# Kernel tuning notes

Hardware: AMD Instinct MI355X
Metric: run time of the kernel (lower is better)

## Reference

```python
"""Hybrid streaming-encoder trunk: DEPTH layers of parallel head groups (Hymba-style).

Each layer: h = RMSNorm(x); one combined input projection h @ w_in whose columns are
partitioned among three head groups:
  A  HGRN2 gated linear recurrence with state expansion (6 heads, 128x128 state per head)
  B  chunked band attention with learned clipped relative-position bias (5 heads)
  C  multi-scale retention, chunkwise-recurrent form (5 heads)
Every group also owns a SiLU gate path of its own width (Mamba-style widening).
Group outputs * silu(gate) are concatenated (768 + 640 + 640 = 2048) and sent through
one output projection, added to the residual. A final RMSNorm closes the trunk.
All mixers are chunk-causal with CHUNK = 64 frames.

Inputs:  x (BATCH, SEQ, D_MODEL) float32 plus per-layer parameters.
Output:  (BATCH, SEQ, D_MODEL).
"""
import jax, jax.numpy as jnp
from jax import lax

D_MODEL = 2048
BATCH = 2
SEQ = 16384
DEPTH = 2

CHUNK = 64
EPS = 1e-6
NEG_INF = -1e30

A_HEADS = 6
A_DK = 128
A_DV = 128
A_QF = A_HEADS * A_DK
A_WIDTH = A_HEADS * A_DV

B_HEADS = 5
B_DH = 128
B_WIDTH = B_HEADS * B_DH
B_PREV_CHUNKS = 8
B_BAND = B_PREV_CHUNKS + 1
REL_CLIP = 128

C_HEADS = 5
C_DK = 64
C_DV = 128
C_QK = C_HEADS * C_DK
C_WIDTH = C_HEADS * C_DV
ROPE_BASE = 10000.0

D_MIX = A_WIDTH + B_WIDTH + C_WIDTH
SPLIT_SIZES = (A_QF, A_QF, A_WIDTH, A_WIDTH,
               B_WIDTH, B_WIDTH, B_WIDTH, B_WIDTH,
               C_QK, C_QK, C_WIDTH, C_WIDTH)
D_IN = 2 * A_QF + 2 * A_WIDTH + 4 * B_WIDTH + 2 * C_QK + 2 * C_WIDTH


def rmsnorm(x, gain):
    x32 = x.astype(jnp.float32)
    y = x32 * lax.rsqrt(jnp.mean(x32 * x32, axis=-1, keepdims=True) + EPS)
    return (y * gain.astype(jnp.float32)).astype(x.dtype)


def split_columns(t):
    parts, start = [], 0
    for size in SPLIT_SIZES:
        parts.append(t[..., start:start + size])
        start += size
    return parts


def hgrn2_group(q, f_logit, i, lb, gain):
    """HGRN2: f = lb + (1-lb) sigmoid(W_f x), k = 1 - f, S_t = diag(f_t) S_{t-1} + k_t i_t^T,
    o_t = S_t^T silu(q_t) / sqrt(dk); per-head RMSNorm. Chunkwise: intra-chunk pairwise decay,
    inter-chunk state carried by lax.scan over chunks.
    q, f_logit: (B,S,A_QF); i: (B,S,A_WIDTH); lb: (A_QF,); gain: (A_DV,). Returns (B,S,A_WIDTH) f32."""
    f32 = jnp.float32
    bsz, s, _ = q.shape
    n = s // CHUNK
    lb = lb.astype(f32)
    z = f_logit.astype(f32)
    log_f = jnp.logaddexp(jnp.log(lb), jnp.log1p(-lb) + jax.nn.log_sigmoid(z))
    k = (1.0 - lb) * jax.nn.sigmoid(-z)
    q = jax.nn.silu(q.astype(f32)) * (A_DK ** -0.5)

    def to_chunks(t, d):
        return t.reshape(bsz, n, CHUNK, A_HEADS, d).transpose(1, 0, 3, 2, 4)

    qc, kc, gc = to_chunks(q, A_DK), to_chunks(k, A_DK), to_chunks(log_f, A_DK)
    vc = to_chunks(i.astype(f32), A_DV)
    causal = jnp.tril(jnp.ones((CHUNK, CHUNK), dtype=bool))

    def step(state, inp):
        qn, kn, vn, gn = inp
        b = jnp.cumsum(gn, axis=2)
        b_last = b[:, :, -1:, :]
        o_inter = jnp.einsum('bhtk,bhkv->bhtv', qn * jnp.exp(b), state)
        diff = b[:, :, :, None, :] - b[:, :, None, :, :]
        decay = jnp.exp(jnp.where(causal[:, :, None], diff, -jnp.inf))
        scores = jnp.einsum('bhtsk,bhsk->bhts', qn[:, :, :, None, :] * decay, kn)
        o = o_inter + jnp.einsum('bhts,bhsv->bhtv', scores, vn)
        new_state = (jnp.exp(b_last[:, :, 0, :])[..., None] * state
                     + jnp.einsum('bhsk,bhsv->bhkv', kn * jnp.exp(b_last - b), vn))
        return new_state, o

    s0 = jnp.zeros((bsz, A_HEADS, A_DK, A_DV), f32)
    _, o = lax.scan(step, s0, (qc, kc, vc, gc))
    o = o * lax.rsqrt(jnp.mean(o * o, axis=-1, keepdims=True) + EPS) * gain.astype(f32)
    return o.transpose(1, 0, 3, 2, 4).reshape(bsz, s, A_WIDTH)


def band_attention_group(q, k, v, rel_bias):
    """Chunked attention: each chunk's queries attend to the gathered band of its own chunk and
    the previous 8 chunks (9*64 keys), plus a learned per-head bias on clipped relative distance.
    q,k,v: (B,S,B_WIDTH); rel_bias: (B_HEADS, 2*REL_CLIP+1). Returns (B,S,B_WIDTH) f32."""
    f32 = jnp.float32
    bsz, s, _ = q.shape
    n = s // CHUNK

    def to_chunks(t):
        return t.reshape(bsz, n, CHUNK, B_HEADS, B_DH).transpose(0, 3, 1, 2, 4)

    qc, kc, vc = to_chunks(q), to_chunks(k), to_chunks(v)
    pad = ((0, 0), (0, 0), (B_PREV_CHUNKS, 0), (0, 0), (0, 0))
    band_idx = jnp.arange(n)[:, None] + jnp.arange(B_BAND)[None, :]
    k_band = jnp.pad(kc, pad)[:, :, band_idx].reshape(bsz, B_HEADS, n, B_BAND * CHUNK, B_DH)
    v_band = jnp.pad(vc, pad)[:, :, band_idx].reshape(bsz, B_HEADS, n, B_BAND * CHUNK, B_DH)

    q_pos = jnp.arange(CHUNK)
    k_pos = jnp.arange(B_BAND * CHUNK) - B_PREV_CHUNKS * CHUNK
    rel = q_pos[:, None] - k_pos[None, :]
    bias = rel_bias[:, jnp.clip(rel, -REL_CLIP, REL_CLIP) + REL_CLIP].astype(f32)
    valid = (jnp.arange(n)[:, None] + jnp.arange(B_BAND * CHUNK)[None, :] // CHUNK) >= B_PREV_CHUNKS

    scores = jnp.einsum('bhnqd,bhnkd->bhnqk', qc, k_band, preferred_element_type=f32)
    scores = scores * (B_DH ** -0.5) + bias[None, :, None]
    scores = jnp.where(valid[None, None, :, None, :], scores, NEG_INF)
    p = jax.nn.softmax(scores, axis=-1)
    o = jnp.einsum('bhnqk,bhnkd->bhnqd', p.astype(v_band.dtype), v_band, preferred_element_type=f32)
    return o.transpose(0, 2, 3, 1, 4).reshape(bsz, s, B_WIDTH)


def apply_rotary(t, cos, sin):
    t1, t2 = t[..., :C_DK // 2], t[..., C_DK // 2:]
    c, s = cos[None, :, None, :], sin[None, :, None, :]
    return jnp.concatenate([t1 * c - t2 * s, t1 * s + t2 * c], axis=-1)


def retention_group(q, k, v, cos, sin):
    """RetNet multi-scale retention, chunkwise-recurrent form, gamma_h = 1 - 2^(-5-h).
    q,k: (B,S,C_QK); v: (B,S,C_WIDTH). Returns (B,S,C_WIDTH) f32 after per-head RMSNorm."""
    f32 = jnp.float32
    bsz, s, _ = q.shape
    n = s // CHUNK
    q = apply_rotary(q.astype(f32).reshape(bsz, s, C_HEADS, C_DK), cos, sin)
    k = apply_rotary(k.astype(f32).reshape(bsz, s, C_HEADS, C_DK), cos, sin) * (C_DK ** -0.5)

    def to_chunks(t, d):
        return t.reshape(bsz, n, CHUNK, C_HEADS, d).transpose(0, 3, 1, 2, 4)

    qc, kc = to_chunks(q, C_DK), to_chunks(k, C_DK)
    vc = to_chunks(v.astype(f32).reshape(bsz, s, C_HEADS, C_DV), C_DV)

    log_gamma = jnp.log1p(-jnp.exp2(-5.0 - jnp.arange(C_HEADS, dtype=f32)))
    pos = jnp.arange(CHUNK, dtype=f32)
    rel = pos[:, None] - pos[None, :]
    decay_mask = jnp.where(rel >= 0, jnp.exp(log_gamma[:, None, None] * jnp.maximum(rel, 0.0)), 0.0)

    scores = jnp.einsum('bhnik,bhnjk->bhnij', qc, kc) * decay_mask[None, :, None]
    o_intra = jnp.einsum('bhnij,bhnjv->bhniv', scores, vc)

    k_dec = kc * jnp.exp(log_gamma[:, None] * (CHUNK - 1 - pos)[None, :])[None, :, None, :, None]
    d_state = jnp.einsum('bhnjk,bhnjv->bhnkv', k_dec, vc)
    chunk_decay = jnp.exp(log_gamma * CHUNK)[None, :, None, None]

    def step(state, ds):
        return chunk_decay * state + ds, state

    s0 = jnp.zeros((bsz, C_HEADS, C_DK, C_DV), f32)
    _, prev_state = lax.scan(step, s0, d_state.transpose(2, 0, 1, 3, 4))
    prev_state = prev_state.transpose(1, 2, 0, 3, 4)
    q_dec = qc * jnp.exp(log_gamma[:, None] * (pos + 1.0)[None, :])[None, :, None, :, None]
    o = o_intra + jnp.einsum('bhnik,bhnkv->bhniv', q_dec, prev_state)
    o = o * lax.rsqrt(jnp.mean(o * o, axis=-1, keepdims=True) + EPS)
    return o.transpose(0, 2, 3, 1, 4).reshape(bsz, s, C_WIDTH)


def hybrid_layer(x, w_in, norm_gain, lb, hgrn_gain, rel_bias, w_out, cos, sin):
    h = rmsnorm(x, norm_gain)
    proj = jnp.einsum('bsd,de->bse', h, w_in)
    aq, af, ai, ag, bq, bk, bv, bg, cq, ck, cv, cg = split_columns(proj)
    ya = hgrn2_group(aq, af, ai, lb, hgrn_gain).astype(x.dtype) * jax.nn.silu(ag)
    yb = band_attention_group(bq, bk, bv, rel_bias).astype(x.dtype) * jax.nn.silu(bg)
    yc = retention_group(cq, ck, cv, cos, sin).astype(x.dtype) * jax.nn.silu(cg)
    y = jnp.concatenate([ya, yb, yc], axis=-1)
    return x + jnp.einsum('bse,ed->bsd', y, w_out)


def setup_inputs(seed: int = 0) -> dict:
    key = jax.random.key(seed)
    ks = jax.random.split(key, 8)
    x = jax.random.normal(ks[0], (BATCH, SEQ, D_MODEL), jnp.float32)
    w_in = jax.random.normal(ks[1], (DEPTH, D_MODEL, D_IN), jnp.float32) * D_MODEL ** -0.5
    norm_gain = 1.0 + 0.05 * jax.random.normal(ks[2], (DEPTH, D_MODEL), jnp.float32)
    lb_logits = 0.5 * jax.random.normal(ks[3], (DEPTH, A_QF), jnp.float32)
    hgrn_norm_gain = 1.0 + 0.05 * jax.random.normal(ks[4], (DEPTH, A_DV), jnp.float32)
    rel_bias = 0.1 * jax.random.normal(ks[5], (DEPTH, B_HEADS, 2 * REL_CLIP + 1), jnp.float32)
    w_out = jax.random.normal(ks[6], (DEPTH, D_MIX, D_MODEL), jnp.float32) * D_MIX ** -0.5
    final_gain = 1.0 + 0.05 * jax.random.normal(ks[7], (D_MODEL,), jnp.float32)
    return {"x": x, "w_in": w_in, "norm_gain": norm_gain, "lb_logits": lb_logits,
            "hgrn_norm_gain": hgrn_norm_gain, "rel_bias": rel_bias, "w_out": w_out,
            "final_gain": final_gain}


def reference(x, w_in, norm_gain, lb_logits, hgrn_norm_gain, rel_bias, w_out, final_gain):
    s = x.shape[1]
    lb_all = jnp.cumsum(jax.nn.softmax(lb_logits.astype(jnp.float32), axis=0), axis=0)
    lb_all = lb_all - lb_all[0:1]
    inv_freq = ROPE_BASE ** (-jnp.linspace(0.0, 1.0, C_DK // 2, dtype=jnp.float32))
    ang = jnp.arange(s, dtype=jnp.float32)[:, None] * inv_freq[None, :]
    cos, sin = jnp.cos(ang), jnp.sin(ang)
    for layer in range(DEPTH):
        x = hybrid_layer(x, w_in[layer], norm_gain[layer], lb_all[layer], hgrn_norm_gain[layer],
                         rel_bias[layer], w_out[layer], cos, sin)
    return rmsnorm(x, final_gain)
```

## Files before the change

kernel.hip:

```cpp
#include <hip/hip_runtime.h>
#include <hip/hip_cooperative_groups.h>
#include <cstdio>
namespace cg = cooperative_groups;

#define LAS __attribute__((address_space(3)))
typedef unsigned short bf16_t;
typedef short bf16x8 __attribute__((ext_vector_type(8)));
typedef short s16x4 __attribute__((ext_vector_type(4)));
typedef float f32x4 __attribute__((ext_vector_type(4)));
typedef float f32x2 __attribute__((ext_vector_type(2)));
typedef unsigned u32x4 __attribute__((ext_vector_type(4)));
typedef unsigned u32x2 __attribute__((ext_vector_type(2)));

constexpr int NTOK = 32768, SEQ = 16384, DM = 2048, NCHB = 256  , NCH = 512;
constexpr int LDP = 7680;
constexpr int DIN = 7552;
constexpr int AQ = 0, AF = 768, AI = 1536, AG = 2304, BQ = 3072, BKC = 3712, BV = 4352, BG = 4992, CQ = 5632, CK = 5952, CV = 6272, CG = 6912;
constexpr int YA = 0, YB = 768, YC = 1408;
constexpr float EPSN = 1e-6f;

constexpr size_t WS_WIN = 0;
constexpr size_t WS_WOUT = WS_WIN + (size_t)2 * LDP * DM * 2;
constexpr size_t WS_H = WS_WOUT + (size_t)2 * DM * DM * 2;
constexpr size_t WS_PROJ = WS_H + (size_t)NTOK * DM * 2;
constexpr size_t WS_STA = WS_PROJ + (size_t)NTOK * LDP * 2;
constexpr size_t WS_STC = WS_STA + (size_t)NCH * 6 * 128 * 128 * 2;
constexpr size_t WS_DEC = WS_STC + (size_t)NCH * 5 * 128 * 64 * 2;
constexpr size_t WS_CS = WS_DEC + (size_t)NCH * 6 * 128 * 4;
constexpr size_t WS_END = WS_CS + (size_t)SEQ * 32 * 8;
constexpr size_t WS_BARB = 16384;
constexpr size_t WS_D1 = WS_END + WS_BARB;
constexpr size_t WS_TOTAL = WS_D1 + (size_t)NTOK * DM * 2;

struct Params {
    const float *x, *w_in, *norm_gain, *lb_logits, *hg_gain, *rel_bias, *w_out, *final_gain;
    float* out; unsigned char* ws;
    int ph_lo, ph_hi;
};

__device__ __forceinline__ const bf16_t* pjp(const bf16_t* proj, int tcol, int W, int h, size_t tok) { return proj + (size_t)tcol * NTOK + ((size_t)h * NTOK + tok) * W; }
typedef __bf16 bf16x2_t __attribute__((ext_vector_type(2)));
__device__ __forceinline__ unsigned cvt_pk_bf16(float lo, float hi) { const f32x2 f = {lo, hi}; const bf16x2_t v = __builtin_convertvector(f, bf16x2_t); return __builtin_bit_cast(unsigned, v); }
__device__ __forceinline__ bf16_t f2bf(float v) { return (bf16_t)(cvt_pk_bf16(v, 0.f) & 0xffffu); }
__device__ __forceinline__ float bf2f(bf16_t u) { return __uint_as_float((unsigned)u << 16); }
__device__ __forceinline__ float bflo(unsigned u) { return __uint_as_float(u << 16); }
__device__ __forceinline__ float bfhi(unsigned u) { return __uint_as_float(u & 0xffff0000u); }
__device__ __forceinline__ float wave_sum(float v) {
#pragma unroll
    for (int o = 1; o < 64; o <<= 1) v += __shfl_xor(v, o);
    return v;
}
__device__ __forceinline__ float rcp_f(float v) { return __builtin_amdgcn_rcpf(v); }
__device__ __forceinline__ float silu_f(float v) { return v * rcp_f(1.f + __expf(-v)); }

__device__ __forceinline__ unsigned off_b(unsigned row, unsigned ch) { return 256u * row + 16u * (ch ^ (((row & 3u) << 2) | ((row >> 2) & 3u))); }
__device__ __forceinline__ bf16x8 row_frag(LAS unsigned char* tile, int rb, int s, int lane) {
    return *(const LAS bf16x8*)(tile + off_b((unsigned)((lane & 15) + 16 * rb), (unsigned)(4 * s + (lane >> 4))));
}
template <bool PERM>
__device__ __forceinline__ bf16x8 tr_frag(LAS unsigned char* tile, int c, int ks, int lane) {
    const unsigned g = lane >> 4, q = (lane & 15) >> 2, p = lane & 3;
    const unsigned r0 = 32u * ks + (PERM ? 4u * g : 8u * g) + q, r1 = r0 + (PERM ? 16u : 4u);
    const unsigned ch = 2u * c + (p >> 1), sub = 8u * (p & 1);
    const s16x4 a = __builtin_amdgcn_ds_read_tr16_b64_v4i16((LAS s16x4*)(tile + off_b(r0, ch) + sub));
    const s16x4 b = __builtin_amdgcn_ds_read_tr16_b64_v4i16((LAS s16x4*)(tile + off_b(r1, ch) + sub));
// ... 183 lines not shown
#undef PG8_WAIT_L
#undef PG8_BAR
#undef PG8_SCHED
}
}

#define LDS_WAIT() asm volatile("s_waitcnt lgkmcnt(0)" ::: "memory")
__device__ __forceinline__ void p0_transpose_item(const float* W, int K, int N, bf16_t* WT, LAS float* scr, int item, int lane, bool stream = false) {
    const int nblk = N / 32, kb = item / nblk, nb = item % nblk, k0 = 64 * kb, n0 = 32 * nb;
#pragma unroll 8
    for (int i = 0; i < 32; ++i) { const int kk = 2 * i + (lane >> 5); scr[kk * 33 + (lane & 31)] = W[(size_t)(k0 + kk) * N + n0 + (lane & 31)]; }
    LDS_WAIT(); asm volatile("" ::: "memory");
    const int c = lane & 7;
#pragma unroll
    for (int j = 0; j < 4; ++j) { const int n = (lane >> 3) + 8 * j; const LAS float* s = scr + (8 * c) * 33 + n;
        u32x4 o; o.x = cvt_pk_bf16(s[0 * 33], s[1 * 33]); o.y = cvt_pk_bf16(s[2 * 33], s[3 * 33]); o.z = cvt_pk_bf16(s[4 * 33], s[5 * 33]); o.w = cvt_pk_bf16(s[6 * 33], s[7 * 33]);
        if (stream) __builtin_nontemporal_store(o, (u32x4*)(WT + (size_t)(n0 + n) * K + k0 + 8 * c)); else *(u32x4*)(WT + (size_t)(n0 + n) * K + k0 + 8 * c) = o; }
    LDS_WAIT(); asm volatile("" ::: "memory");
}
template <bool FINAL>
__device__ __forceinline__ void norm_row(int row, const float* src, const bf16_t* d1, const bf16_t* d2, const f32x4 (&gv)[8], bf16_t* dsth, float* dstf, int lane, bf16_t* xb = nullptr) {
    const float* xr = src + (size_t)row * DM;
    f32x4 v[8]; float ss = 0.f;
#pragma unroll
    for (int j = 0; j < 8; ++j) v[j] = *(const f32x4*)(xr + 4 * (lane + 64 * j));
    if (d1) {
#pragma unroll
        for (int j = 0; j < 8; ++j) { const u32x2 a = *(const u32x2*)(d1 + (size_t)row * DM + 4 * (lane + 64 * j));
            v[j][0] += bflo(a.x); v[j][1] += bfhi(a.x); v[j][2] += bflo(a.y); v[j][3] += bfhi(a.y); } }
    if (d2) {
#pragma unroll
        for (int j = 0; j < 8; ++j) { const u32x2 a = *(const u32x2*)(d2 + (size_t)row * DM + 4 * (lane + 64 * j));
            v[j][0] += bflo(a.x); v[j][1] += bfhi(a.x); v[j][2] += bflo(a.y); v[j][3] += bfhi(a.y); } }
    if (xb) {
#pragma unroll
        for (int j = 0; j < 8; ++j) { u32x2 w; w.x = cvt_pk_bf16(v[j][0], v[j][1]); w.y = cvt_pk_bf16(v[j][2], v[j][3]); *(u32x2*)(xb + (size_t)row * DM + 4 * (lane + 64 * j)) = w; } }
#pragma unroll
    for (int j = 0; j < 8; ++j) ss += (v[j][0] * v[j][0] + v[j][1] * v[j][1]) + (v[j][2] * v[j][2] + v[j][3] * v[j][3]);
    const float r = rsqrtf(wave_sum(ss) * (1.f / DM) + EPSN);
#pragma unroll
    for (int j = 0; j < 8; ++j) { const f32x4 o = v[j] * r * gv[j];
        if (FINAL) __builtin_nontemporal_store(o, (f32x4*)(dstf + (size_t)row * DM + 4 * (lane + 64 * j)));
        else { u32x2 w; w.x = cvt_pk_bf16(o[0], o[1]); w.y = cvt_pk_bf16(o[2], o[3]); *(u32x2*)(dsth + (size_t)row * DM + 4 * (lane + 64 * j)) = w; } }
}
__device__ __forceinline__ void phase_final(const bf16_t* a, const bf16_t* b, const float* gain, float* dst, int tid) {
    const int wave = tid >> 6, lane = tid & 63;
    f32x4 gv[8];
#pragma unroll
    for (int j = 0; j < 8; ++j) gv[j] = *(const f32x4*)(gain + 4 * (lane + 64 * j));
    for (int row = blockIdx.x * 8 + wave; row < NTOK; row += gridDim.x * 8) {
        f32x4 v[8]; float ss = 0.f;
#pragma unroll
        for (int j = 0; j < 8; ++j) { const u32x2 p = *(const u32x2*)(a + (size_t)row * DM + 4 * (lane + 64 * j)), q = *(const u32x2*)(b + (size_t)row * DM + 4 * (lane + 64 * j));
            v[j][0] = bflo(p.x) + bflo(q.x); v[j][1] = bfhi(p.x) + bfhi(q.x); v[j][2] = bflo(p.y) + bflo(q.y); v[j][3] = bfhi(p.y) + bfhi(q.y);
            ss += (v[j][0] * v[j][0] + v[j][1] * v[j][1]) + (v[j][2] * v[j][2] + v[j][3] * v[j][3]); }
        const float r = rsqrtf(wave_sum(ss) * (1.f / DM) + EPSN);
#pragma unroll
        for (int j = 0; j < 8; ++j) __builtin_nontemporal_store(v[j] * r * gv[j], (f32x4*)(dst + (size_t)row * DM + 4 * (lane + 64 * j)));
    }
}
template <bool FINAL>
__device__ __forceinline__ void phase_norm(const float* src, const bf16_t* d1, const bf16_t* d2, const float* gain, bf16_t* dsth, float* dstf, int tid, bf16_t* xb = nullptr) {
    const int wave = tid >> 6, lane = tid & 63;
    f32x4 gv[8];
#pragma unroll
    for (int j = 0; j < 8; ++j) gv[j] = *(const f32x4*)(gain + 4 * (lane + 64 * j));
    for (int row = blockIdx.x * 8 + wave; row < NTOK; row += gridDim.x * 8) norm_row<FINAL>(row, src, d1, d2, gv, dsth, dstf, lane, xb);
}

__device__ __forceinline__ void phase_prep(const Params& P, LAS unsigned char* lds, int tid) {
    const int wave = tid >> 6, lane = tid & 63;
    LAS float* scr = (LAS float*)(lds + wave * 8704);
    const int gw = blockIdx.x * 8 + wave, NGW = gridDim.x * 8;
    constexpr int I_IN = (DM / 64) * (DIN / 32), I_OUT = (DM / 64) * (DM / 32);
    bf16_t* win = (bf16_t*)(P.ws + WS_WIN); bf16_t* wout = (bf16_t*)(P.ws + WS_WOUT);
    static_assert(2 * (I_IN + I_OUT) == 256 * 75 && NTOK == 256 * 128, "interleave pattern");
    f32x4 gv[8];
#pragma unroll
    for (int j = 0; j < 8; ++j) gv[j] = *(const f32x4*)(P.norm_gain + 4 * (lane + 64 * j));
    for (int u = gw; u < 256 * 203; u += NGW) {
        const int q = u / 203, rr = u % 203;
        if (rr >= 75) { norm_row<false>(q * 128 + (rr - 75), P.x, nullptr, nullptr, gv, (bf16_t*)(P.ws + WS_H), nullptr, lane); continue; }
        int r = q * 75 + rr;
        if (r < 2 * I_IN) { const int l = r / I_IN; r -= l * I_IN; p0_transpose_item(P.w_in + (size_t)l * DM * DIN, DM, DIN, win + (size_t)l * LDP * DM, scr, r, lane, l != 0); }
        else { r -= 2 * I_IN; const int l = r / I_OUT; r -= l * I_OUT; p0_transpose_item(P.w_out + (size_t)l * DM * DM, DM, DM, wout + (size_t)l * DM * DM, scr, r, lane, l != 0); }
    }
    const int gt = blockIdx.x * 512 + tid, NT = gridDim.x * 512;
    for (int i = gt; i < 2 * 32768; i += NT) { const int l = i >> 15, c = i & 32767; *(u32x4*)(win + (size_t)l * LDP * DM + (size_t)DIN * DM + (size_t)c * 8) = (u32x4){0u, 0u, 0u, 0u}; }
    float2* cs = (float2*)(P.ws + WS_CS);
    for (int i = gt; i < SEQ * 32; i += NT) { const int pos = i >> 5, f = i & 31;
        const float inv = exp2f(-(float)f * (13.287712379549449f / 31.0f));
        const float ang = (float)pos * inv;
        double rev = (double)ang * 0.15915494309189535; rev -= floor(rev);
        const float fr = (float)rev;
        cs[i] = make_float2(__builtin_amdgcn_cosf(fr), __builtin_amdgcn_sinf(fr)); }
}

constexpr int L_T0 = 0, L_T1 = 16384, L_T2 = 32768, L_T3 = 49152, L_T4 = 65536, L_AUX = 98304;

template <int DK>
__device__ __forceinline__ void ds_core(LAS unsigned char* kd, LAS unsigned char* vt, bf16_t* ST, int w, int lane) {
    const int g = lane >> 4, c15 = lane & 15;
    constexpr int NVB = (DK == 128) ? 8 : 4;
    const int kb = (DK == 128) ? w : (w & 3), vb0 = (DK == 128) ? 0 : 4 * (w >> 2);
    const unsigned ka = tr_addr<false>(lane, kb), ka1 = tr_addr_n1(lane, kb);
    bf16x8 a[2], vf[2][NVB];
#pragma unroll
    for (int ks = 0; ks < 2; ++ks) { a[ks] = tr_frag_n(kd, ka, ka1, ks);
#pragma unroll
        for (int i = 0; i < NVB; ++i) vf[ks][i] = tr_frag_n(vt, tr_addr<false>(lane, vb0 + i), tr_addr_n1(lane, vb0 + i), ks); }
    f32x4 acc[NVB];
#pragma unroll
    for (int i = 0; i < NVB; ++i) acc[i] = (f32x4){0.f, 0.f, 0.f, 0.f};
    __builtin_amdgcn_s_setprio(1);
#pragma unroll
    for (int ks = 0; ks < 2; ++ks)
#pragma unroll
        for (int i = 0; i < NVB; ++i) acc[i] = mfma16(a[ks], vf[ks][i], acc[i]);
    __builtin_amdgcn_s_setprio(0);
#pragma unroll
    for (int i = 0; i < NVB; ++i) { const int vb = vb0 + i;
        u32x2 o; o.x = cvt_pk_bf16(acc[i][0], acc[i][1]); o.y = cvt_pk_bf16(acc[i][2], acc[i][3]);
        *(u32x2*)(ST + (size_t)(16 * vb + c15) * DK + 16 * kb + 4 * g) = o; }
}

template <int DK, bool ISC>
__device__ __forceinline__ void out_core(LAS unsigned char* qs, LAS unsigned char* ks, LAS unsigned char* qi, LAS unsigned char* vt, LAS unsigned char* st, LAS float* red,
                                         float gl2, LAS unsigned char* gate, const float* gain, bf16_t* y, int w, int lane) {
    constexpr int KS = DK / 32;
    const int tb = w & 3, vh = w >> 2, g = lane >> 4, c15 = lane & 15, t = 16 * tb + c15;
    unsigned ra[KS];
#pragma unroll
    for (int kk = 0; kk < KS; ++kk) ra[kk] = row_addr(lane, kk);
    bf16x8 qf[KS], qif[KS];
#pragma unroll
    for (int kk = 0; kk < KS; ++kk) qf[kk] = row_frag_a(qs, ra[kk], tb);
    f32x4 accs[4];
#pragma unroll
    for (int sb = 0; sb < 4; ++sb) accs[sb] = (f32x4){0.f, 0.f, 0.f, 0.f};
    {   bf16x8 kf[2][4];
#pragma unroll
        for (int sb = 0; sb < 4; ++sb) kf[0][sb] = row_frag_a(ks, ra[0], sb);
#pragma unroll
        for (int kk = 0; kk < KS; ++kk) {
            if (kk + 1 < KS) {
#pragma unroll
                for (int sb = 0; sb < 4; ++sb) kf[(kk + 1) & 1][sb] = row_frag_a(ks, ra[kk + 1 < KS ? kk + 1 : 0], sb); }
#pragma unroll
            for (int sb = 0; sb < 4; ++sb) accs[sb] = mfma16(kf[kk & 1][sb], qf[kk], accs[sb]); } }
#pragma unroll
    for (int kk = 0; kk < KS; ++kk) qif[kk] = row_frag_a(qi, ra[kk], tb);
    unsigned va[4];
// ... 112 lines not shown
        __syncthreads();
        if (it + G < 3072) a3_load(R, P, it + G, tid);
        float f0[8], f1[8], q0[8], q1[8]; float t0 = 1.f, t1 = 1.f;
#pragma unroll
        for (int i = 0; i < 8; ++i) { const unsigned zz = *(const LAS unsigned*)(lds + R_Z + (8 * w + i) * 256 + 4 * kp), qq = *(const LAS unsigned*)(lds + R_Q + (8 * w + i) * 256 + 4 * kp);
            f0[i] = lb0 + om0 * rcp_f(1.f + __expf(-bflo(zz))); f1[i] = lb1 + om1 * rcp_f(1.f + __expf(-bfhi(zz))); t0 *= f0[i]; t1 *= f1[i];
            q0[i] = silu_f(bflo(qq)) * 0.08838834764831845f; q1[i] = silu_f(bfhi(qq)) * 0.08838834764831845f; }
        *(LAS f32x2*)(part + w * 128 + 2 * kp) = (f32x2){t0, t1};
        __syncthreads();
        float p0 = 1.f, p1 = 1.f, x0 = 1.f, x1 = 1.f;
#pragma unroll
        for (int g2 = 0; g2 < 8; ++g2) { const f32x2 tv = *(const LAS f32x2*)(part + g2 * 128 + 2 * kp);
            if (g2 < w) { p0 *= tv[0]; p1 *= tv[1]; }
            if ((w < 4) ? (g2 > w && g2 < 4) : (g2 >= 4 && g2 < w)) { x0 *= tv[0]; x1 *= tv[1]; } }
#define A3_PUT(REG, ROW, VA, VB) *(LAS unsigned*)(lds + (REG) + off_b((unsigned)(ROW), (unsigned)(kp >> 2)) + 4 * (kp & 3)) = cvt_pk_bf16((VA), (VB))
        if (w >= 4) {
#pragma unroll
            for (int i = 0; i < 8; ++i) { const int row = 8 * w + i; p0 *= f0[i]; p1 *= f1[i]; x0 *= f0[i]; x1 *= f1[i];
                A3_PUT(R_2, row, q0[i] * p0, q1[i] * p1);
                A3_PUT(R_Z, row, q0[i] * x0, q1[i] * x1);
                A3_PUT(R_Q, row, (1.f - f0[i]) * rcp_f(fmaxf(x0, 1e-35f)), (1.f - f1[i]) * rcp_f(fmaxf(x1, 1e-35f))); }
        } else {
#pragma unroll
            for (int i = 0; i < 8; ++i) { p0 *= f0[i]; p1 *= f1[i]; A3_PUT(R_2, 8 * w + i, q0[i] * p0, q1[i] * p1); }
#pragma unroll
            for (int i = 7; i >= 0; --i) { const int row = 8 * w + i;
                A3_PUT(R_Z, row, q0[i] * rcp_f(fmaxf(x0, 1e-35f)), q1[i] * rcp_f(fmaxf(x1, 1e-35f)));
                A3_PUT(R_Q, row, (1.f - f0[i]) * x0, (1.f - f1[i]) * x1);
                x0 *= f0[i]; x1 *= f1[i]; }
        }
#undef A3_PUT
        __syncthreads();
        out_core<128, false>(lds + R_Z, lds + R_Q, lds + R_2, lds + R_V, lds + R_ST, part + 1024, 0.f,
                             lds + R_G, P.hg_gain + layer * 128, (bf16_t*)(P.ws + WS_H) + (size_t)tok0 * DM + YA + h * 128, w, lane);
    }
}
__device__ __forceinline__ float c_gl2(int h) { return log2f(1.f - exp2f(-5.f - (float)h)); }
struct C1Regs { u32x4 kq, v[2]; f32x4 cs[2]; };
__device__ __forceinline__ void c_load_cs(f32x4 (&csr)[2], const Params& P, int n, int tid) {
    const float* cs = (const float*)(P.ws + WS_CS);
#pragma unroll
    for (int u = 0; u < 2; ++u) csr[u] = *(const f32x4*)(cs + ((size_t)(n * 64 + (tid >> 4) + 32 * u) * 32 + 2 * (tid & 15)) * 2);
}
#define C_PUT(REG, ROW, COL, VA, VB) *(LAS unsigned*)(lds + (REG) + off_b((unsigned)(ROW), (unsigned)((COL) >> 3)) + 2 * ((COL) & 7)) = cvt_pk_bf16((VA), (VB))
__device__ __forceinline__ void c1_load(C1Regs& R, const Params& P, int item, int tid) {
    const int cidx = item / 5, h = item % 5, n = cidx & 255; const bf16_t* proj = (const bf16_t*)(P.ws + WS_PROJ);
    R.kq = *(const u32x4*)(pjp(proj, CK, 64, h, cidx * 64 + (tid >> 3)) + (tid & 7) * 8);
#pragma unroll
    for (int u = 0; u < 2; ++u) { const int i = tid + 512 * u; R.v[u] = *(const u32x4*)(pjp(proj, CV, 128, h, cidx * 64 + (i >> 4)) + (i & 15) * 8); }
    c_load_cs(R.cs, P, n, tid);
}
__device__ __forceinline__ void c1_phase(const Params& P, LAS unsigned char* lds, int tid) {
    const int w = tid >> 6, lane = tid & 63, ip = tid & 15, i0 = 2 * ip, r0 = tid >> 4, G = gridDim.x;
    C1Regs R; int it = blockIdx.x; if (it < 2560) c1_load(R, P, it, tid);
    for (; it < 2560; it += G) {
        const int cidx = it / 5, h = it % 5; const float gl2 = c_gl2(h);
        *(LAS u32x4*)(lds + R_Q + (tid >> 3) * 256 + (tid & 7) * 16) = R.kq;
#pragma unroll
        for (int u = 0; u < 2; ++u) swz_put(lds + R_V, tid + 512 * u, R.v[u]);
        f32x4 cs[2];
#pragma unroll
        for (int u = 0; u < 2; ++u) cs[u] = R.cs[u];
        __syncthreads();
        if (it + G < 2560) c1_load(R, P, it + G, tid);
#pragma unroll
        for (int u = 0; u < 2; ++u) { const int j = r0 + 32 * u; const f32x4 c = cs[u];
            const unsigned klo = *(const LAS unsigned*)(lds + R_Q + j * 256 + 4 * ip), khi = *(const LAS unsigned*)(lds + R_Q + j * 256 + 64 + 4 * ip);
            const float sc = 0.125f * exp2f(gl2 * (float)(63 - j));
            const float a1 = bflo(klo), a2 = bflo(khi), b1 = bfhi(klo), b2 = bfhi(khi);
            C_PUT(R_Z, j, i0, (a1 * c[0] - a2 * c[1]) * sc, (b1 * c[2] - b2 * c[3]) * sc);
            C_PUT(R_Z, j, 32 + i0, (a1 * c[1] + a2 * c[0]) * sc, (b1 * c[3] + b2 * c[2]) * sc); }
        __syncthreads();
        ds_core<64>(lds + R_Z, lds + R_V, (bf16_t*)(P.ws + WS_STC) + (size_t)(cidx * 5 + h) * 8192, w, lane);
        __syncthreads();
    }
}
struct C3Regs { u32x4 q, kk, v[2], g[2], st[2]; f32x4 cs[2]; };
__device__ __forceinline__ void c3_load(C3Regs& R, const Params& P, int item, int tid) {
    const int cidx = item / 5, h = item % 5, n = cidx & 255; const bf16_t* proj = (const bf16_t*)(P.ws + WS_PROJ);
    { const size_t o = (size_t)(cidx * 64 + (tid >> 3)) * 64 + (tid & 7) * 8; R.q = *(const u32x4*)(pjp(proj, CQ, 64, h, 0) + o); R.kk = *(const u32x4*)(pjp(proj, CK, 64, h, 0) + o); }
#pragma unroll
    for (int u = 0; u < 2; ++u) { const int i = tid + 512 * u; const size_t o = (size_t)(cidx * 64 + (i >> 4)) * 128 + (i & 15) * 8;
        R.v[u] = *(const u32x4*)(pjp(proj, CV, 128, h, 0) + o); R.g[u] = *(const u32x4*)(pjp(proj, CG, 128, h, 0) + o); }
    const bf16_t* st = (const bf16_t*)(P.ws + WS_STC) + (size_t)(cidx * 5 + h) * 8192;
#pragma unroll
    for (int u = 0; u < 2; ++u) R.st[u] = *(const u32x4*)(st + (size_t)(tid + 512 * u) * 8);
    c_load_cs(R.cs, P, n, tid);
}
__device__ __forceinline__ void c3_phase(const Params& P, LAS unsigned char* lds, int tid) {
    const int w = tid >> 6, lane = tid & 63, ip = tid & 15, i0 = 2 * ip, r0 = tid >> 4, G = gridDim.x;
    C3Regs R; int it = blockIdx.x; if (it < 2560) c3_load(R, P, it, tid);
    for (; it < 2560; it += G) {
        const int cidx = it / 5, h = it % 5, tok0 = cidx * 64; const float gl2 = c_gl2(h);
        *(LAS u32x4*)(lds + R_G + 16384 + (tid >> 3) * 256 + (tid & 7) * 16) = R.q;
        *(LAS u32x4*)(lds + R_G + 16384 + (tid >> 3) * 256 + 128 + (tid & 7) * 16) = R.kk;
#pragma unroll
        for (int u = 0; u < 2; ++u) { const int c = tid + 512 * u; swz_put(lds + R_V, c, R.v[u]); raw_put(lds + R_G, c, R.g[u]);
            *(LAS u32x4*)(lds + R_ST + off_b((unsigned)(c >> 3), (unsigned)(c & 7))) = R.st[u]; }
        f32x4 cs[2];
#pragma unroll
        for (int u = 0; u < 2; ++u) cs[u] = R.cs[u];
        __syncthreads();
        if (it + G < 2560) c3_load(R, P, it + G, tid);
        LAS unsigned char* rqk = lds + R_G + 16384;
#pragma unroll
        for (int u = 0; u < 2; ++u) { const int j = r0 + 32 * u; const f32x4 c = cs[u];
            const unsigned qlo = *(const LAS unsigned*)(rqk + j * 256 + 4 * ip), qhi = *(const LAS unsigned*)(rqk + j * 256 + 64 + 4 * ip);
            const unsigned klo = *(const LAS unsigned*)(rqk + j * 256 + 128 + 4 * ip), khi = *(const LAS unsigned*)(rqk + j * 256 + 192 + 4 * ip);
            const float dq = exp2f(gl2 * (float)(j + 1));
            const float qa0 = bflo(qlo) * c[0] - bflo(qhi) * c[1], qb0 = bflo(qlo) * c[1] + bflo(qhi) * c[0];
            const float qa1 = bfhi(qlo) * c[2] - bfhi(qhi) * c[3], qb1 = bfhi(qlo) * c[3] + bfhi(qhi) * c[2];
            C_PUT(R_Z, j, i0, qa0, qa1); C_PUT(R_Z, j, 32 + i0, qb0, qb1);
            C_PUT(R_2, j, i0, qa0 * dq, qa1 * dq); C_PUT(R_2, j, 32 + i0, qb0 * dq, qb1 * dq);
            C_PUT(R_Q, j, i0, (bflo(klo) * c[0] - bflo(khi) * c[1]) * 0.125f, (bfhi(klo) * c[2] - bfhi(khi) * c[3]) * 0.125f);
            C_PUT(R_Q, j, 32 + i0, (bflo(klo) * c[1] + bflo(khi) * c[0]) * 0.125f, (bfhi(klo) * c[3] + bfhi(khi) * c[2]) * 0.125f); }
        __syncthreads();
        out_core<64, true>(lds + R_Z, lds + R_Q, lds + R_2, lds + R_V, lds + R_ST, (LAS float*)(lds + R_AUX) + 512, gl2,
                           lds + R_G, nullptr, (bf16_t*)(P.ws + WS_H) + (size_t)tok0 * DM + YC + h * 128, w, lane);
    }
}
#undef C_PUT

__device__ __forceinline__ void b_item(const Params& P, int layer, LAS unsigned char* lds, int item, int tid) {
    const int b = item / 320, rem = item % 320, h = rem / 64, m = rem % 64, w = tid >> 6, lane = tid & 63;
    const int qc = w >> 1, th = w & 1, g = lane >> 4, c15 = lane & 15;
    const bf16_t* proj = (const bf16_t*)(P.ws + WS_PROJ);
    const size_t tok0 = (size_t)b * SEQ + (size_t)m * 256;
    LAS unsigned char* Qt = lds + 0; LAS unsigned char* KV = lds + 65536; LAS float* bias = (LAS float*)(lds + 131072);
    tile_load<256, 16>(Qt, pjp(proj, BQ, 128, h, tok0), 128, tid);
    for (int i = tid; i < 257; i += 512) bias[i] = P.rel_bias[(size_t)(layer * 5 + h) * 257 + i];
    const int jst = (8 - 4 * m) > 0 ? (8 - 4 * m) : 0;
    const long krow = (long)b * SEQ + (long)(4 * m - 8) * 64;
    const bf16_t* kbase = pjp(proj, BKC, 128, h, 0) + krow * 128; const bf16_t* vbase = pjp(proj, BV, 128, h, 0) + krow * 128;
    unsigned soff[2];
#pragma unroll
    for (int u = 0; u < 2; ++u) { const unsigned i = tid + 512 * u, row = i >> 4, ch = (i & 15) ^ (((row & 3u) << 2) | ((row >> 2) & 3u)); soff[u] = row * 128 + ch * 8; }
    const unsigned ldsw = (unsigned)__builtin_amdgcn_readfirstlane(w) * 1024u;
#define B_DMA(J, BUF) do { const long jo_ = (long)(J) * 64 * 128; _Pragma("unroll") for (int u = 0; u < 2; ++u) { \
        __builtin_amdgcn_global_load_lds((const unsigned*)(kbase + jo_ + soff[u]), (LAS unsigned*)(KV + (BUF) * 32768 + ldsw + u * 8192), 16, 0, 0); \
        __builtin_amdgcn_global_load_lds((const unsigned*)(vbase + jo_ + soff[u]), (LAS unsigned*)(KV + (BUF) * 32768 + 16384 + ldsw + u * 8192), 16, 0, 0); } } while (0)
    B_DMA(jst, 0);
    __syncthreads();
    LAS unsigned char* Qw = Qt + 4096 * (qc * 4 + th * 2);
    float mrun[2] = {-1e30f, -1e30f}, lrun[2] = {0.f, 0.f}; const float bfar = bias[256];
    unsigned kaddr[4], vaddr[8];
#pragma unroll
    for (int kk = 0; kk < 4; ++kk) kaddr[kk] = row_addr(lane, kk);
#pragma unroll
    for (int vb = 0; vb < 8; ++vb) vaddr[vb] = tr_addr<true>(lane, vb);
    f32x4 acco[2][8];
#pragma unroll
// ... 30 lines not shown
                const float mn = fmaxf(mrun[u], mt); alpha[u] = __expf(mrun[u] - mn); mrun[u] = mn;
                float ls = 0.f;
#pragma unroll
                for (int sb = 0; sb < 4; ++sb)
#pragma unroll
                    for (int r = 0; r < 4; ++r) { const float pe = __expf(accs[u][sb][r] - mn); accs[u][sb][r] = pe; ls += pe; }
                lrun[u] = lrun[u] * alpha[u] + ls;
                pf[u][0] = pack8(accs[u][0], accs[u][1]); pf[u][1] = pack8(accs[u][2], accs[u][3]); }
            __builtin_amdgcn_s_setprio(1);
#pragma unroll
            for (int vb = 0; vb < 8; ++vb) { acco[0][vb] = acco[0][vb] * alpha[0]; acco[1][vb] = acco[1][vb] * alpha[1];
#pragma unroll
                for (int ks = 0; ks < 2; ++ks) { const bf16x8 vf = tr_frag_a<true>(Vt, vaddr[vb], ks);
                    acco[0][vb] = mfma16(vf, pf[0][ks], acco[0][vb]); acco[1][vb] = mfma16(vf, pf[1][ks], acco[1][vb]); } }
            __builtin_amdgcn_s_setprio(0);
        }
    };
#pragma unroll 1
    for (int j = jst; j < 12; ++j) {
        const int buf = (j - jst) & 1;
        asm volatile("s_waitcnt vmcnt(0)" ::: "memory");
        __syncthreads();
        if (j + 1 < 12) B_DMA(j + 1, buf ^ 1);
        step(j, KV + buf * 32768, KV + buf * 32768 + 16384);
    }
    __syncthreads();
#undef B_DMA
#pragma unroll
    for (int u = 0; u < 2; ++u) {
        float l = lrun[u]; l += __shfl_xor(l, 16); l += __shfl_xor(l, 32);
        const float inv = rcp_f(l);
        const size_t tok = tok0 + 64 * qc + 32 * th + 16 * u + c15;
        const bf16_t* gate = pjp(proj, BG, 128, h, tok);
        bf16_t* y = (bf16_t*)(P.ws + WS_H) + tok * DM + YB + h * 128;
#pragma unroll
        for (int vb = 0; vb < 8; ++vb) { const int v0 = 16 * vb + 4 * g; const u32x2 gt2 = *(const u32x2*)(gate + v0);
            u32x2 o; o.x = cvt_pk_bf16(acco[u][vb][0] * inv * silu_f(bflo(gt2.x)), acco[u][vb][1] * inv * silu_f(bfhi(gt2.x)));
            o.y = cvt_pk_bf16(acco[u][vb][2] * inv * silu_f(bflo(gt2.y)), acco[u][vb][3] * inv * silu_f(bfhi(gt2.y)));
            *(u32x2*)(y + v0) = o; }
    }
}

__device__ __forceinline__ void phase_scan(const Params& P, int tid) {
    const int gt = blockIdx.x * 512 + tid, NT = gridDim.x * 512;
    for (int idx = gt; idx < 49152 + 20480; idx += NT) {
        if (idx < 49152) {
            const int bh = idx >> 12, e = (idx & 4095) * 4, b = bh / 6, h = bh % 6, k = e & 127;
            bf16_t* sp = (bf16_t*)(P.ws + WS_STA) + (size_t)(b * 256 * 6 + h) * 16384 + e;
            const float* dp = (const float*)(P.ws + WS_DEC) + (size_t)(b * 256 * 6 + h) * 128 + k;
            f32x4 S = (f32x4){0.f, 0.f, 0.f, 0.f};
            for (int n0 = 0; n0 < 256; n0 += 16) {
                u32x2 d[16]; f32x4 dc[16];
#pragma unroll
                for (int j = 0; j < 16; ++j) { d[j] = *(const u32x2*)(sp + (size_t)(n0 + j) * (6 * 16384)); dc[j] = *(const f32x4*)(dp + (size_t)(n0 + j) * 768); }
#pragma unroll
                for (int j = 0; j < 16; ++j) { u32x2 o; o.x = cvt_pk_bf16(S[0], S[1]); o.y = cvt_pk_bf16(S[2], S[3]);
                    S[0] = dc[j][0] * S[0] + bflo(d[j].x); S[1] = dc[j][1] * S[1] + bfhi(d[j].x); S[2] = dc[j][2] * S[2] + bflo(d[j].y); S[3] = dc[j][3] * S[3] + bfhi(d[j].y);
                    *(u32x2*)(sp + (size_t)(n0 + j) * (6 * 16384)) = o; }
            }
        } else {
            const int i2 = idx - 49152, bh = i2 >> 11, e = (i2 & 2047) * 4, b = bh / 5, h = bh % 5;
            bf16_t* sp = (bf16_t*)(P.ws + WS_STC) + (size_t)(b * 256 * 5 + h) * 8192 + e;
            const float cd = exp2f(64.f * c_gl2(h));
            f32x4 S = (f32x4){0.f, 0.f, 0.f, 0.f};
            for (int n0 = 0; n0 < 256; n0 += 16) {
                u32x2 d[16];
#pragma unroll
// ... 85 lines not shown
    XcdBarrier xb = xcd_barrier_post((unsigned*)(P0.ws + WS_END), xst);
    for (int ph = P0.ph_lo; ph < P0.ph_hi; ++ph) {
        if (ph > P0.ph_lo) { if (P0.ph_lo < 0) grid.sync();   xcd_barrier(xb); }
        Params P = P0; int tid = threadIdx.x;
        { size_t z0 = 0, z1 = 0, z2 = 0; asm volatile("" : "+s"(z0), "+s"(z1), "+s"(z2), "+v"(tid));
          P.ws = P0.ws + z0; P.out = P0.out + z1; P.x = P0.x + z2; P.w_in = P0.w_in + z0; P.norm_gain = P0.norm_gain + z1; P.lb_logits = P0.lb_logits + z2;
          P.hg_gain = P0.hg_gain + z0; P.rel_bias = P0.rel_bias + z1; P.w_out = P0.w_out + z2; P.final_gain = P0.final_gain + z0; }
        if (ph == 0) { phase_prep(P, lds, tid); continue; }
        const int layer = (ph - 1) / 6, sub = (ph - 1) % 6;
        {
        if (sub == 0) {
            pg8::Gemm gm{(const bf16_t*)(P.ws + WS_H), (const bf16_t*)(P.ws + WS_WIN) + (size_t)layer * LDP * DM, NTOK, LDP, DM};
            pg8::StaticOrder S; S.init(NTOK, LDP, (int)gridDim.x, (int)blockIdx.x);
            pg8::EpiProj E{(bf16_t*)(P.ws + WS_PROJ)};
            pg8::gemm_phase(lds, gm, S, E);
        } else if (sub == 1) {
            a1_phase(P, layer, lds, tid);
            c1_phase(P, lds, tid);
        } else if (sub == 2) {
            phase_scan(P, tid);
            {
                unsigned* ctr = (unsigned*)(P.ws + WS_END) + 3584 + layer; LAS int* sit = (LAS int*)(lds + 132608);
                for (;;) {
                    if (tid == 0) *sit = (int)atomicAdd(ctr, 1u);
                    __syncthreads();
                    const int it = *sit;
                    __syncthreads();
                    if (it >= 640) break;
                    b_item(P, layer, lds, it, tid);
                }
            }
        } else if (sub == 3) {
            a3_phase(P, layer, lds, tid); __syncthreads();
            c3_phase(P, lds, tid);
        } else if (sub == 4) {
            pg8::Gemm gm{(const bf16_t*)(P.ws + WS_H), (const bf16_t*)(P.ws + WS_WOUT) + (size_t)layer * DM * DM, NTOK, DM, DM};
            pg8::StaticOrder S; S.init(NTOK, DM, (int)gridDim.x, (int)blockIdx.x);
            pg8::EpiBf16 E{(bf16_t*)(P.ws + (layer == 0 ? WS_D1 : WS_PROJ)), DM};
            pg8::gemm_phase(lds, gm, S, E);
        } else {
            if (layer == 0) phase_norm<false>(P.x, (const bf16_t*)(P.ws + WS_D1), nullptr, P.norm_gain + DM, (bf16_t*)(P.ws + WS_H), nullptr, tid, (bf16_t*)(P.ws + WS_D1));
            else phase_final((const bf16_t*)(P.ws + WS_D1), (const bf16_t*)(P.ws + WS_PROJ), P.final_gain, P.out, tid);
        }
        }
    }
}

constexpr int NPHASES = 13;
constexpr int LDS_BYTES = 131072 + 8192;

extern "C" void kernel_launch(void* const* d_in, const int* in_sizes, int n_in, void* d_out, int out_size, void* d_ws, size_t ws_size, hipStream_t stream) {
    static int grid = 0;
    if (grid == 0) {
        if (n_in != 8 || ws_size < WS_TOTAL) { fprintf(stderr, "kernel_launch: unexpected inputs (n_in %d, ws %zu < %zu)\n", n_in, ws_size, (size_t)WS_END); grid = -1; return; }
        if (hipFuncSetAttribute((const void*)hybrid_fwd, hipFuncAttributeMaxDynamicSharedMemorySize, LDS_BYTES) != hipSuccess) { fprintf(stderr, "hipFuncSetAttribute failed\n"); grid = -1; return; }
        int dev = 0, cus = 0, per_cu = 0;
        (void)hipGetDevice(&dev); (void)hipDeviceGetAttribute(&cus, hipDeviceAttributeMultiprocessorCount, dev);
        (void)hipOccupancyMaxActiveBlocksPerMultiprocessor(&per_cu, (const void*)hybrid_fwd, 512, LDS_BYTES);
        if (per_cu < 1) { fprintf(stderr, "occupancy query says 0 blocks per CU\n"); per_cu = 1; }
        (void)hipGetLastError();
        grid = cus;
    }
    if (grid < 0) return;
    Params p{};
    p.x = (const float*)d_in[0]; p.w_in = (const float*)d_in[1]; p.norm_gain = (const float*)d_in[2]; p.lb_logits = (const float*)d_in[3];
    p.hg_gain = (const float*)d_in[4]; p.rel_bias = (const float*)d_in[5]; p.w_out = (const float*)d_in[6]; p.final_gain = (const float*)d_in[7];
    p.out = (float*)d_out; p.ws = (unsigned char*)d_ws;
    if (hipMemsetAsync((unsigned char*)d_ws + WS_END, 0, WS_BARB, stream) != hipSuccess) { fprintf(stderr, "memset of the barrier words failed\n"); return; }
    p.ph_lo = 0; p.ph_hi = NPHASES;
    void* args[] = {&p};
    hipError_t e = hipLaunchCooperativeKernel((const void*)hybrid_fwd, dim3(grid), dim3(512), args, LDS_BYTES, stream);
    if (e != hipSuccess) fprintf(stderr, "cooperative launch failed: %s (grid %d)\n", hipGetErrorString(e), grid);
}
```

Baseline: 3.458 ms.

## Reconstruct residual from normed activations and row RMS instead of storing bf16 copy

After the layer-0 residual add, the normalization phase no longer writes a bf16 copy of the residual stream. It stores only a per-row RMS scalar. The final phase rebuilds the residual as normed_h * rms / gain from the layer-1 input buffer, which is kept intact by redirecting layer-1 mixer outputs and the output GEMM input to the freed D1 buffer. This removes a full NTOK x DM bf16 write per run, but adds a division by the gain, which can amplify bf16 rounding error where gain values are small. It also drops the s_setprio hints around the MFMA loop in ds_core.

```diff
diff --git a/kernel.hip b/kernel.hip
--- a/kernel.hip
+++ b/kernel.hip
@@ -30,7 +30,8 @@
 constexpr size_t WS_END = WS_CS + (size_t)SEQ * 32 * 8;
 constexpr size_t WS_BARB = 16384;
 constexpr size_t WS_D1 = WS_END + WS_BARB;
-constexpr size_t WS_TOTAL = WS_D1 + (size_t)NTOK * DM * 2;
+constexpr size_t WS_RR = WS_D1 + (size_t)NTOK * DM * 2;
+constexpr size_t WS_TOTAL = WS_RR + (size_t)NTOK * 4;
 
 struct Params {
     const float *x, *w_in, *norm_gain, *lb_logits, *hg_gain, *rel_bias, *w_out, *final_gain;
@@ -280,27 +281,27 @@
 #pragma unroll
         for (int j = 0; j < 8; ++j) { const u32x2 a = *(const u32x2*)(d2 + (size_t)row * DM + 4 * (lane + 64 * j));
             v[j][0] += bflo(a.x); v[j][1] += bfhi(a.x); v[j][2] += bflo(a.y); v[j][3] += bfhi(a.y); } }
-    if (xb) {
-#pragma unroll
-        for (int j = 0; j < 8; ++j) { u32x2 w; w.x = cvt_pk_bf16(v[j][0], v[j][1]); w.y = cvt_pk_bf16(v[j][2], v[j][3]); *(u32x2*)(xb + (size_t)row * DM + 4 * (lane + 64 * j)) = w; } }
 #pragma unroll
     for (int j = 0; j < 8; ++j) ss += (v[j][0] * v[j][0] + v[j][1] * v[j][1]) + (v[j][2] * v[j][2] + v[j][3] * v[j][3]);
-    const float r = rsqrtf(wave_sum(ss) * (1.f / DM) + EPSN);
+    const float msq = wave_sum(ss) * (1.f / DM) + EPSN, r = rsqrtf(msq);
+    if (xb && lane == 0) ((float*)xb)[row] = sqrtf(msq);
 #pragma unroll
     for (int j = 0; j < 8; ++j) { const f32x4 o = v[j] * r * gv[j];
         if (FINAL) __builtin_nontemporal_store(o, (f32x4*)(dstf + (size_t)row * DM + 4 * (lane + 64 * j)));
         else { u32x2 w; w.x = cvt_pk_bf16(o[0], o[1]); w.y = cvt_pk_bf16(o[2], o[3]); *(u32x2*)(dsth + (size_t)row * DM + 4 * (lane + 64 * j)) = w; } }
 }
-__device__ __forceinline__ void phase_final(const bf16_t* a, const bf16_t* b, const float* gain, float* dst, int tid) {
+__device__ __forceinline__ void phase_final(const bf16_t* h1, const bf16_t* d2, const float* rr, const float* g1, const float* gain, float* dst, int tid) {
     const int wave = tid >> 6, lane = tid & 63;
-    f32x4 gv[8];
-#pragma unroll
-    for (int j = 0; j < 8; ++j) gv[j] = *(const f32x4*)(gain + 4 * (lane + 64 * j));
+    f32x4 gv[8], ig[8];
+#pragma unroll
+    for (int j = 0; j < 8; ++j) { gv[j] = *(const f32x4*)(gain + 4 * (lane + 64 * j)); const f32x4 t = *(const f32x4*)(g1 + 4 * (lane + 64 * j));
+        ig[j] = (f32x4){rcp_f(t[0]), rcp_f(t[1]), rcp_f(t[2]), rcp_f(t[3])}; }
     for (int row = blockIdx.x * 8 + wave; row < NTOK; row += gridDim.x * 8) {
+        const float sc = rr[row];
         f32x4 v[8]; float ss = 0.f;
 #pragma unroll
-        for (int j = 0; j < 8; ++j) { const u32x2 p = *(const u32x2*)(a + (size_t)row * DM + 4 * (lane + 64 * j)), q = *(const u32x2*)(b + (size_t)row * DM + 4 * (lane + 64 * j));
-            v[j][0] = bflo(p.x) + bflo(q.x); v[j][1] = bfhi(p.x) + bfhi(q.x); v[j][2] = bflo(p.y) + bflo(q.y); v[j][3] = bfhi(p.y) + bfhi(q.y);
+        for (int j = 0; j < 8; ++j) { const u32x2 p = *(const u32x2*)(h1 + (size_t)row * DM + 4 * (lane + 64 * j)), q = *(const u32x2*)(d2 + (size_t)row * DM + 4 * (lane + 64 * j));
+            v[j][0] = bflo(p.x) * sc * ig[j][0] + bflo(q.x); v[j][1] = bfhi(p.x) * sc * ig[j][1] + bfhi(q.x); v[j][2] = bflo(p.y) * sc * ig[j][2] + bflo(q.y); v[j][3] = bfhi(p.y) * sc * ig[j][3] + bfhi(q.y);
             ss += (v[j][0] * v[j][0] + v[j][1] * v[j][1]) + (v[j][2] * v[j][2] + v[j][3] * v[j][3]); }
         const float r = rsqrtf(wave_sum(ss) * (1.f / DM) + EPSN);
 #pragma unroll
@@ -360,12 +361,10 @@
     f32x4 acc[NVB];
 #pragma unroll
     for (int i = 0; i < NVB; ++i) acc[i] = (f32x4){0.f, 0.f, 0.f, 0.f};
-    __builtin_amdgcn_s_setprio(1);
 #pragma unroll
     for (int ks = 0; ks < 2; ++ks)
 #pragma unroll
         for (int i = 0; i < NVB; ++i) acc[i] = mfma16(a[ks], vf[ks][i], acc[i]);
-    __builtin_amdgcn_s_setprio(0);
 #pragma unroll
     for (int i = 0; i < NVB; ++i) { const int vb = vb0 + i;
         u32x2 o; o.x = cvt_pk_bf16(acc[i][0], acc[i][1]); o.y = cvt_pk_bf16(acc[i][2], acc[i][3]);
@@ -544,7 +543,7 @@
 #undef A3_PUT
         __syncthreads();
         out_core<128, false>(lds + R_Z, lds + R_Q, lds + R_2, lds + R_V, lds + R_ST, part + 1024, 0.f,
-                             lds + R_G, P.hg_gain + layer * 128, (bf16_t*)(P.ws + WS_H) + (size_t)tok0 * DM + YA + h * 128, w, lane);
+                             lds + R_G, P.hg_gain + layer * 128, (bf16_t*)(P.ws + (layer == 0 ? WS_H : WS_D1)) + (size_t)tok0 * DM + YA + h * 128, w, lane);
     }
 }
 __device__ __forceinline__ float c_gl2(int h) { return log2f(1.f - exp2f(-5.f - (float)h)); }
@@ -599,7 +598,7 @@
     for (int u = 0; u < 2; ++u) R.st[u] = *(const u32x4*)(st + (size_t)(tid + 512 * u) * 8);
     c_load_cs(R.cs, P, n, tid);
 }
-__device__ __forceinline__ void c3_phase(const Params& P, LAS unsigned char* lds, int tid) {
+__device__ __forceinline__ void c3_phase(const Params& P, int layer, LAS unsigned char* lds, int tid) {
     const int w = tid >> 6, lane = tid & 63, ip = tid & 15, i0 = 2 * ip, r0 = tid >> 4, G = gridDim.x;
     C3Regs R; int it = blockIdx.x; if (it < 2560) c3_load(R, P, it, tid);
     for (; it < 2560; it += G) {
@@ -628,7 +627,7 @@
             C_PUT(R_Q, j, 32 + i0, (bflo(klo) * c[1] + bflo(khi) * c[0]) * 0.125f, (bfhi(klo) * c[3] + bfhi(khi) * c[2]) * 0.125f); }
         __syncthreads();
         out_core<64, true>(lds + R_Z, lds + R_Q, lds + R_2, lds + R_V, lds + R_ST, (LAS float*)(lds + R_AUX) + 512, gl2,
-                           lds + R_G, nullptr, (bf16_t*)(P.ws + WS_H) + (size_t)tok0 * DM + YC + h * 128, w, lane);
+                           lds + R_G, nullptr, (bf16_t*)(P.ws + (layer == 0 ? WS_H : WS_D1)) + (size_t)tok0 * DM + YC + h * 128, w, lane);
     }
 }
 #undef C_PUT
@@ -725,7 +724,7 @@
         const float inv = rcp_f(l);
         const size_t tok = tok0 + 64 * qc + 32 * th + 16 * u + c15;
         const bf16_t* gate = pjp(proj, BG, 128, h, tok);
-        bf16_t* y = (bf16_t*)(P.ws + WS_H) + tok * DM + YB + h * 128;
+        bf16_t* y = (bf16_t*)(P.ws + (layer == 0 ? WS_H : WS_D1)) + tok * DM + YB + h * 128;
 #pragma unroll
         for (int vb = 0; vb < 8; ++vb) { const int v0 = 16 * vb + 4 * g; const u32x2 gt2 = *(const u32x2*)(gate + v0);
             u32x2 o; o.x = cvt_pk_bf16(acco[u][vb][0] * inv * silu_f(bflo(gt2.x)), acco[u][vb][1] * inv * silu_f(bfhi(gt2.x)));
@@ -877,15 +876,15 @@
             }
         } else if (sub == 3) {
             a3_phase(P, layer, lds, tid); __syncthreads();
-            c3_phase(P, lds, tid);
+            c3_phase(P, layer, lds, tid);
         } else if (sub == 4) {
-            pg8::Gemm gm{(const bf16_t*)(P.ws + WS_H), (const bf16_t*)(P.ws + WS_WOUT) + (size_t)layer * DM * DM, NTOK, DM, DM};
+            pg8::Gemm gm{(const bf16_t*)(P.ws + (layer == 0 ? WS_H : WS_D1)), (const bf16_t*)(P.ws + WS_WOUT) + (size_t)layer * DM * DM, NTOK, DM, DM};
             pg8::StaticOrder S; S.init(NTOK, DM, (int)gridDim.x, (int)blockIdx.x);
             pg8::EpiBf16 E{(bf16_t*)(P.ws + (layer == 0 ? WS_D1 : WS_PROJ)), DM};
             pg8::gemm_phase(lds, gm, S, E);
         } else {
-            if (layer == 0) phase_norm<false>(P.x, (const bf16_t*)(P.ws + WS_D1), nullptr, P.norm_gain + DM, (bf16_t*)(P.ws + WS_H), nullptr, tid, (bf16_t*)(P.ws + WS_D1));
-            else phase_final((const bf16_t*)(P.ws + WS_D1), (const bf16_t*)(P.ws + WS_PROJ), P.final_gain, P.out, tid);
+            if (layer == 0) phase_norm<false>(P.x, (const bf16_t*)(P.ws + WS_D1), nullptr, P.norm_gain + DM, (bf16_t*)(P.ws + WS_H), nullptr, tid, (bf16_t*)(P.ws + WS_RR));
+            else phase_final((const bf16_t*)(P.ws + WS_H), (const bf16_t*)(P.ws + WS_PROJ), (const float*)(P.ws + WS_RR), P.norm_gain + DM, P.final_gain, P.out, tid);
         }
         }
     }
```

Measured after the change: 3.398 ms. About the same (-1.7%).
